# Performance work log

Hardware: AMD Instinct MI355X
Metric: run time of the kernel (lower is better)

## Reference

```python
import math
import jax, jax.numpy as jnp
from jax import lax
import numpy as np

D_MODEL = 1024
BATCH = 8
SEQ = 2048
DEPTH = 2

D_FF = 2816
HALF_STEP = 0.5
N_MOD = 9
EPS = 1e-6

SB_HEADS = 4
SB_DIM = 64
SB_BLOCK = 128
SB_W = SB_HEADS * SB_DIM

GDN_HEADS = 4
GDN_DK = 128
GDN_DV = 128
GDN_CONV = 4
GDN_CHUNK = 64
GDN_WK = GDN_HEADS * GDN_DK
GDN_WV = GDN_HEADS * GDN_DV

HG_HEADS = 4
HG_DK = 64
HG_DV = 64
HG_CHUNK = 64
HG_WK = HG_HEADS * HG_DK
HG_WV = HG_HEADS * HG_DV

D_MIX = SB_W + GDN_WV + HG_WV
IN_SIZES = (SB_W, SB_W, SB_W, GDN_WK, GDN_WK, GDN_WV, GDN_WV, GDN_HEADS, GDN_HEADS,
            HG_WK, HG_WK, HG_WV, HG_WV)
D_IN = sum(IN_SIZES)
SPLITS = tuple(int(s) for s in np.cumsum(IN_SIZES)[:-1])


def _rms_norm(x, gain):
    x32 = x.astype(jnp.float32)
    y = x32 * lax.rsqrt(jnp.mean(x32 * x32, axis=-1, keepdims=True) + EPS)
    return (y * gain.astype(jnp.float32)).astype(x.dtype)


def _l2_normalize(x):
    x32 = x.astype(jnp.float32)
    return x32 * lax.rsqrt(jnp.sum(x32 * x32, axis=-1, keepdims=True) + EPS)


def _modulate(h, shift, scale):
    return h * (1.0 + scale[:, None, :]) + shift[:, None, :]


def _swiglu(h, w_in, w_out):
    gate, up = jnp.split(h @ w_in, 2, axis=-1)
    return (jax.nn.silu(gate) * up) @ w_out


def _causal_depthwise_conv(x, w):
    return lax.conv_general_dilated(
        x, w[:, None, :].astype(x.dtype), window_strides=(1,),
        padding=((GDN_CONV - 1, 0),), dimension_numbers=('NWC', 'WIO', 'NWC'),
        feature_group_count=x.shape[-1])


def _to_chunks(x, chunk):
    b, t, h = x.shape[:3]
    x = x.reshape((b, t // chunk, chunk, h) + x.shape[3:])
    x = jnp.moveaxis(x, 3, 2)
    return jnp.moveaxis(x, 1, 0)


def _from_chunks(o):
    n, b, h, c, e = o.shape
    return o.transpose(1, 0, 3, 2, 4).reshape(b, n * c, h, e)


def _stick_breaking_attention(q, k, v):
    seq, d = q.shape[1], q.shape[3]
    q = q.transpose(0, 2, 1, 3).astype(jnp.float32)
    k = k.transpose(0, 2, 1, 3).astype(jnp.float32)
    v = v.transpose(0, 2, 1, 3).astype(jnp.float32)
    scale = d ** -0.5
    outs = []
    for blk in range(seq // SB_BLOCK):
        start = blk * SB_BLOCK
        end = start + SB_BLOCK
        qb = q[:, :, start:end]
        kb = k[:, :, :end]
        vb = v[:, :, :end]
        z = jnp.einsum('bhtd,bhsd->bhts', qb, kb) * scale
        t_idx = start + jnp.arange(SB_BLOCK)[:, None]
        s_idx = jnp.arange(end)[None, :]
        causal = s_idx < t_idx
        log_keep = jnp.where(causal, -jax.nn.softplus(z), 0.0)
        between = lax.cumsum(log_keep, axis=3, reverse=True) - log_keep
        log_w = jnp.where(causal, jax.nn.log_sigmoid(z) + between, -jnp.inf)
        outs.append(jnp.einsum('bhts,bhsd->bhtd', jnp.exp(log_w), vb))
    o = jnp.concatenate(outs, axis=2)
    return o.transpose(0, 2, 1, 3)


def _gated_delta_rule(q, k, v, log_a, beta):
    c = GDN_CHUNK
    dk, dv = q.shape[-1], v.shape[-1]
    q, k, v = (_to_chunks(t, c) for t in (q, k, v))
    log_a = _to_chunks(log_a, c)
    beta = _to_chunks(beta, c)
    g = jnp.cumsum(log_a, axis=-1)
    incl = jnp.tril(jnp.ones((c, c), dtype=bool))
    strict = jnp.tril(jnp.ones((c, c), dtype=bool), k=-1)
    decay = jnp.exp(jnp.where(incl, g[..., :, None] - g[..., None, :], -jnp.inf))
    k_beta = k * beta[..., None]
    a_kk = jnp.where(strict, jnp.einsum('nbhcd,nbhsd->nbhcs', k_beta, k) * decay, 0.0)
    eye = jnp.eye(c, dtype=jnp.float32)
    rhs = jnp.concatenate([v * beta[..., None], k_beta * jnp.exp(g)[..., None]], axis=-1)
    sol = lax.linalg.triangular_solve(eye + a_kk, rhs, left_side=True, lower=True,
                                      unit_diagonal=True)
    u, w = sol[..., :dv], sol[..., dv:]
    a_qk = jnp.einsum('nbhcd,nbhsd->nbhcs', q, k) * decay
    q_dec = q * jnp.exp(g)[..., None]
    k_dec = k * jnp.exp(g[..., -1:] - g)[..., None]
    chunk_decay = jnp.exp(g[..., -1])

    def step(state, xs):
        u_c, w_c, a_c, qd_c, kd_c, cd_c = xs
        v_new = u_c - jnp.einsum('bhcd,bhde->bhce', w_c, state)
        o = jnp.einsum('bhcd,bhde->bhce', qd_c, state) + jnp.einsum('bhcs,bhse->bhce', a_c, v_new)
        state = state * cd_c[..., None, None] + jnp.einsum('bhcd,bhce->bhde', kd_c, v_new)
        return state, o

    state0 = jnp.zeros(q.shape[1:3] + (dk, dv), jnp.float32)
    _, o = lax.scan(step, state0, (u, w, a_qk, q_dec, k_dec, chunk_decay))
    return _from_chunks(o)


def _hgrn2_recurrence(q, k, v, log_f):
    c = HG_CHUNK
    dk, dv = q.shape[-1], v.shape[-1]
    q, k, v, log_f = (_to_chunks(t, c) for t in (q, k, v, log_f))
    b = jnp.cumsum(log_f, axis=-2)
    incl = jnp.tril(jnp.ones((c, c), dtype=bool))[:, :, None]

    def step(state, xs):
        q_c, k_c, v_c, b_c = xs
        pair = jnp.exp(jnp.where(incl, b_c[..., :, None, :] - b_c[..., None, :, :], -jnp.inf))
        attn = jnp.einsum('bhtd,bhtsd,bhsd->bhts', q_c, pair, k_c)
        b_last = b_c[..., -1:, :]
        o = (jnp.einsum('bhtd,bhde->bhte', q_c * jnp.exp(b_c), state)
             + jnp.einsum('bhts,bhse->bhte', attn, v_c))
        state = (jnp.exp(b_last[..., 0, :])[..., None] * state
                 + jnp.einsum('bhsd,bhse->bhde', k_c * jnp.exp(b_last - b_c), v_c))
        return state, o

    state0 = jnp.zeros(q.shape[1:3] + (dk, dv), jnp.float32)
    _, o = lax.scan(step, state0, (q, k, v, b))
    return _from_chunks(o)


def _hybrid_mixer(h, w_in, conv_w, A_log, dt_bias, sb_gain, gdn_gain, hg_gain, lower_bound, w_out):
    bsz, seq, _ = h.shape
    f32 = jnp.float32
    proj = h @ w_in
    (sb_q, sb_k, sb_v, gd_q, gd_k, gd_v, gd_z, gd_b, gd_a,
     hg_q, hg_f, hg_i, hg_g) = jnp.split(proj, SPLITS, axis=-1)

    def heads(t, n):
        return t.reshape(bsz, seq, n, -1)

    o_sb = _stick_breaking_attention(heads(sb_q, SB_HEADS), heads(sb_k, SB_HEADS),
                                     heads(sb_v, SB_HEADS))
    o_sb = _rms_norm(o_sb, sb_gain).reshape(bsz, seq, SB_W)

    qkv = jax.nn.silu(_causal_depthwise_conv(jnp.concatenate([gd_q, gd_k, gd_v], axis=-1), conv_w))
    gq, gk, gv = jnp.split(qkv, [GDN_WK, 2 * GDN_WK], axis=-1)
    gq = _l2_normalize(heads(gq, GDN_HEADS)) * (GDN_DK ** -0.5)
    gk = _l2_normalize(heads(gk, GDN_HEADS))
    gv = heads(gv, GDN_HEADS).astype(f32)
    beta = jax.nn.sigmoid(gd_b.astype(f32))
    log_a = -jnp.exp(A_log.astype(f32)) * jax.nn.softplus(gd_a.astype(f32) + dt_bias.astype(f32))
    o_gd = _gated_delta_rule(gq, gk, gv, log_a, beta)
    o_gd = (_rms_norm(o_gd, gdn_gain) * jax.nn.silu(heads(gd_z, GDN_HEADS).astype(f32)))
    o_gd = o_gd.reshape(bsz, seq, GDN_WV)

    lb = lower_bound.astype(f32)
    f_pre = hg_f.astype(f32)
    log_f = jnp.logaddexp(jnp.log(lb), jnp.log1p(-lb) + jax.nn.log_sigmoid(f_pre))
    k_in = (1.0 - lb) * jax.nn.sigmoid(-f_pre)
    q_c = jax.nn.silu(hg_q.astype(f32))
    o_hg = _hgrn2_recurrence(heads(q_c, HG_HEADS), heads(k_in, HG_HEADS),
                             heads(hg_i.astype(f32), HG_HEADS), heads(log_f, HG_HEADS))
    o_hg = (_rms_norm(o_hg, hg_gain) * jax.nn.silu(heads(hg_g, HG_HEADS).astype(f32)))
    o_hg = o_hg.reshape(bsz, seq, HG_WV)

    o = jnp.concatenate([o_sb.astype(f32), o_gd, o_hg], axis=-1).astype(h.dtype)
    return o @ w_out


def setup_inputs(seed: int = 0) -> dict:
    key = jax.random.key(seed)
    ks = jax.random.split(key, 24)

    def nrm(k, shape, scale):
        return jax.random.normal(k, shape, jnp.float32) * scale

    def gain(k, shape):
        return 1.0 + nrm(k, shape, 0.02)

    dt = jnp.exp(jax.random.uniform(ks[10], (DEPTH, GDN_HEADS), jnp.float32,
                                    minval=math.log(1e-3), maxval=math.log(1e-1)))
    return {
        'x': nrm(ks[0], (BATCH, SEQ, D_MODEL), 1.0),
        'c': nrm(ks[1], (BATCH, D_MODEL), 1.0),
        'ffn1_norm': gain(ks[2], (DEPTH, D_MODEL)),
        'ffn1_w_in': nrm(ks[3], (DEPTH, D_MODEL, 2 * D_FF), D_MODEL ** -0.5),
        'ffn1_w_out': nrm(ks[4], (DEPTH, D_FF, D_MODEL), D_FF ** -0.5),
        'mix_norm': gain(ks[5], (DEPTH, D_MODEL)),
        'mix_w_in': nrm(ks[6], (DEPTH, D_MODEL, D_IN), D_MODEL ** -0.5),
        'gdn_conv_w': nrm(ks[7], (DEPTH, GDN_CONV, GDN_WK * 2 + GDN_WV), GDN_CONV ** -0.5),
        'gdn_A_log': jnp.log(jax.random.uniform(ks[8], (DEPTH, GDN_HEADS), jnp.float32,
                                                minval=1.0, maxval=16.0)),
        'gdn_dt_bias': dt + jnp.log(-jnp.expm1(-dt)),
        'sb_out_norm': gain(ks[11], (DEPTH, SB_DIM)),
        'gdn_out_norm': gain(ks[12], (DEPTH, GDN_DV)),
        'hg_out_norm': gain(ks[13], (DEPTH, HG_DV)),
        'hg_lb_logits': nrm(ks[14], (DEPTH, HG_WK), 0.1),
        'mix_w_out': nrm(ks[15], (DEPTH, D_MIX, D_MODEL), D_MIX ** -0.5),
        'ffn2_norm': gain(ks[16], (DEPTH, D_MODEL)),
        'ffn2_w_in': nrm(ks[17], (DEPTH, D_MODEL, 2 * D_FF), D_MODEL ** -0.5),
        'ffn2_w_out': nrm(ks[18], (DEPTH, D_FF, D_MODEL), D_FF ** -0.5),
        'ada_w': nrm(ks[19], (DEPTH, D_MODEL, N_MOD * D_MODEL), 0.5 * D_MODEL ** -0.5),
        'ada_b': nrm(ks[20], (DEPTH, N_MOD * D_MODEL), 0.01),
        'final_norm': gain(ks[21], (D_MODEL,)),
    }


def reference(x, c, ffn1_norm, ffn1_w_in, ffn1_w_out, mix_norm, mix_w_in, gdn_conv_w,
              gdn_A_log, gdn_dt_bias, sb_out_norm, gdn_out_norm, hg_out_norm, hg_lb_logits,
              mix_w_out, ffn2_norm, ffn2_w_in, ffn2_w_out, ada_w, ada_b, final_norm):
    lb_cum = jnp.cumsum(jax.nn.softmax(hg_lb_logits.astype(jnp.float32), axis=0), axis=0)
    lower_bounds = lb_cum - lb_cum[0:1]
    c_act = jax.nn.silu(c)
    bsz = x.shape[0]
    for layer in range(DEPTH):
        mod = (c_act @ ada_w[layer] + ada_b[layer]).reshape(bsz, N_MOD, D_MODEL)
        m = [mod[:, i] for i in range(N_MOD)]
        h = _modulate(_rms_norm(x, ffn1_norm[layer]), m[0], m[1])
        x = x + HALF_STEP * m[2][:, None, :] * _swiglu(h, ffn1_w_in[layer], ffn1_w_out[layer])
        h = _modulate(_rms_norm(x, mix_norm[layer]), m[3], m[4])
        y = _hybrid_mixer(h, mix_w_in[layer], gdn_conv_w[layer], gdn_A_log[layer],
                          gdn_dt_bias[layer], sb_out_norm[layer], gdn_out_norm[layer],
                          hg_out_norm[layer], lower_bounds[layer], mix_w_out[layer])
        x = x + m[5][:, None, :] * y
        h = _modulate(_rms_norm(x, ffn2_norm[layer]), m[6], m[7])
        x = x + HALF_STEP * m[8][:, None, :] * _swiglu(h, ffn2_w_in[layer], ffn2_w_out[layer])
    return _rms_norm(x, final_norm)
```

## Files before the change

kernel.hip:

```cpp
#include <hip/hip_runtime.h>
#include <hip/hip_cooperative_groups.h>
#include <cstdio>
#include <cstdint>
namespace cg = cooperative_groups;
#ifndef PROBE
#define PROBE 0
#endif
__device__ __forceinline__ int tid_l() { int t = threadIdx.x; asm volatile("" : "+v"(t)); return t; }
namespace pg8 {
#define PG8_LAS __attribute__((address_space(3)))
typedef unsigned short bf16_t;
typedef short bf16x8 __attribute__((ext_vector_type(8)));
typedef float f32x4 __attribute__((ext_vector_type(4)));
typedef unsigned u32x4 __attribute__((ext_vector_type(4)));
constexpr int BM = 256, BK = 64, HALF = 128, HTB = HALF * BK * 2  , STAGE_BYTES = 8 * HTB, NXCD = 8, WGM = 8;

__host__ __device__ __forceinline__ int lds_byte(int r, int c) { const int st = (r >> 4) * 2 + (c >> 5), rr = r & 15, cc = c & 31, ob = rr * 64 + cc * 2; return st * 1024 + (ob ^ (((ob >> 9) & 1) << 5)); }
__host__ __device__ __forceinline__ void stage_rc(int b, int& R, int& C) { const int st = b / 1024, sb = b % 1024, swz = sb ^ (((sb >> 9) & 1) << 5); R = (st >> 1) * 16 + swz / 64; C = (st & 1) * 32 + (swz % 64) / 2; }
__host__ __device__ __forceinline__ int perm32(int rho) { const int n = rho >> 4, i = rho & 15; return 8 * (i >> 2) + 4 * n + (i & 3); }

struct Unit { int pm, pn; };
struct Gemm { const bf16_t* A; const bf16_t* Bt; int M, N, K; };

struct StaticOrder {
// ... 158 lines not shown
        }
        if constexpr (ALIGN_EPI) { if (wr == 0) PG8_BAR; }
        if constexpr (!Epi::AFTER_DRAIN) { E(acc, cur, wr, wc, fr, fq); S.done(cur); }
        if (!has_next) break;
#pragma unroll
        for (int a = 0; a < 2; ++a)
#pragma unroll
            for (int b = 0; b < 2; ++b)
#pragma unroll
                for (int m = 0; m < 4; ++m)
#pragma unroll
                    for (int n = 0; n < 2; ++n) acc[a][b][m][n] = (f32x4){0.f, 0.f, 0.f, 0.f};
        cur = nxt; cA = nA; cB = nB; ++ui;
        if constexpr (ALIGN_EPI) { if (wr == 1) PG8_BAR; }
    }
    PG8_WAIT_V(0);
    if constexpr (!ALIGN_EPI) { if (wr == 0) PG8_BAR; }
    PG8_BAR;
    if constexpr (Epi::AFTER_DRAIN) { E.fused(acc, cur, wr, wc, fr, fq, lds, wid, lane); S.done(cur); }
#undef PG8_SA
#undef PG8_SB
#undef PG8_STAGE
#undef PG8_LDA
#undef PG8_LDB
#undef PG8_MMA
#undef PG8_WAIT_V
#undef PG8_WAIT_L
#undef PG8_BAR
#undef PG8_SCHED
}
}
#define LAS __attribute__((address_space(3)))
typedef unsigned short bf16;
typedef float f32x4 __attribute__((ext_vector_type(4)));
typedef float f32x2 __attribute__((ext_vector_type(2)));
typedef unsigned u32x4 __attribute__((ext_vector_type(4)));
typedef unsigned u32x2 __attribute__((ext_vector_type(2)));

constexpr int D = 1024, BATCH = 8, SEQ = 2048, M = BATCH * SEQ, DFF = 2816, NMODC = 9 * 1024, DIN = 3848, NPROJ = 3840;
constexpr int NWAVES = 8, NTHR = 512;
constexpr float EPS = 1e-6f;
constexpr int PC_SBQ = 0, PC_SBK = 256, PC_SBV = 512, PC_GQ = 768, PC_GZ = 2304, PC_HQ = 2816, PC_HF = 3072, PC_HI = 3328, PC_HG = 3584;
constexpr size_t MiB = 1u << 20;
constexpr size_t WS_MOD = 0, MOD_BYTES = (size_t)2 * 8 * NMODC * 4, WS_BAR = 768 * 1024, WS_TASK = 800 * 1024, ZERO_BYTES = 1 * MiB;
constexpr size_t WS_BA = 1 * MiB, WS_GS = 2 * MiB, WS_W1IN = 3 * MiB, WS_W1OUT = 14 * MiB, WS_WMI = 20 * MiB, WS_WMO = 28 * MiB, WS_W2IN = 30 * MiB, WS_W2OUT = 41 * MiB;
constexpr size_t WS_H = 47 * MiB, WS_PROJ = 79 * MiB, WS_QD = 199 * MiB, WS_W = 215 * MiB, WS_U = 231 * MiB, WS_OMIX = 247 * MiB, WS_KDT = 263 * MiB, WS_AQK = 279 * MiB, WS_VT = 287 * MiB, WS_CD = 295 * MiB, WS_P3 = 296 * MiB, WS_END = 304 * MiB;
constexpr int LDS_BYTES = 147456;

struct Params { const float* in[21]; float* out; unsigned char* ws; };

__device__ __forceinline__ float bflo(unsigned u) { return __uint_as_float(u << 16); }
__device__ __forceinline__ float bfhi(unsigned u) { return __uint_as_float(u & 0xffff0000u); }
typedef __bf16 bf16x2v_t __attribute__((ext_vector_type(2)));
__device__ __forceinline__ unsigned pk2(float lo, float hi) { const f32x2 v = {lo, hi}; return __builtin_bit_cast(unsigned, __builtin_convertvector(v, bf16x2v_t)); }
__device__ __forceinline__ unsigned f2bf(float f) { return pk2(f, 0.f) & 0xffffu; }
__device__ __forceinline__ float wave_sum(float v) {
#pragma unroll
    for (int o = 1; o < 64; o <<= 1) v += __shfl_xor(v, o);
    return v;
}
template <int CTRL> __device__ __forceinline__ float dpp_mov(float x) { return __int_as_float(__builtin_amdgcn_update_dpp(0, __float_as_int(x), CTRL, 0xF, 0xF, false)); }
__device__ __forceinline__ float rlane(float x, int l) { return __uint_as_float(__builtin_amdgcn_readlane(__float_as_uint(x), l)); }
__device__ __forceinline__ float wave_sum_fast(float x) {
    x += dpp_mov<0xB1>(x); x += dpp_mov<0x4E>(x); x += dpp_mov<0x141>(x); x += dpp_mov<0x140>(x);
    return (rlane(x, 0) + rlane(x, 16)) + (rlane(x, 32) + rlane(x, 48));
}
__device__ __forceinline__ float silu(float g) { return g * __builtin_amdgcn_rcpf(1.0f + __expf(-g)); }
__device__ __forceinline__ float softplus_precise(float x) { return fmaxf(x, 0.f) + log1pf(expf(-fabsf(x))); }

__device__ __forceinline__ void phase_ada(const Params& p, LAS unsigned char* lds) {
    LAS float* sc = (LAS float*)lds;
    const float* c = p.in[1];
    for (int i = tid_l(); i < 8 * 1024; i += NTHR) { const float v = c[i]; sc[i] = v / (1.0f + expf(-v)); }
    __syncthreads();
    float* MOD = (float*)(p.ws + WS_MOD);
    for (int item = blockIdx.x; item < 288; item += gridDim.x) {
        const int l = item / 144, r = item % 144, cgp = r >> 3, ks = r & 7;
        const int n = cgp * 512 + tid_l();
        const float* W = p.in[18] + (size_t)l * 1024 * NMODC + n;
        float acc[8];
#pragma unroll
        for (int b = 0; b < 8; ++b) acc[b] = 0.f;
        for (int k = ks * 128; k < ks * 128 + 128; ++k) { const float w = W[(size_t)k * NMODC];
#pragma unroll
            for (int b = 0; b < 8; ++b) acc[b] += sc[b * 1024 + k] * w; }
        const float bias = (ks == 0) ? p.in[19][l * NMODC + n] : 0.f;
#pragma unroll
        for (int b = 0; b < 8; ++b) atomicAdd(&MOD[(size_t)(l * 8 + b) * NMODC + n], acc[b] + bias);
    }
    __syncthreads();
}

__device__ __forceinline__ void transpose_item(const float* W, int Nsrc, int K, int k0, int nsrc0, bf16* WT, int drow0, LAS float* scr, int lane) {
#pragma unroll 8
    for (int i = 0; i < 32; ++i) { const int kk = 2 * i + (lane >> 5); scr[kk * 33 + (lane & 31)] = W[(size_t)(k0 + kk) * Nsrc + nsrc0 + (lane & 31)]; }
    asm volatile("s_waitcnt lgkmcnt(0)" ::: "memory");
    const int c = lane & 7;
#pragma unroll
    for (int j = 0; j < 4; ++j) { const int n = (lane >> 3) + 8 * j; const LAS float* s = scr + (8 * c) * 33 + n;
        u32x4 o; o.x = pk2(s[0 * 33], s[1 * 33]); o.y = pk2(s[2 * 33], s[3 * 33]); o.z = pk2(s[4 * 33], s[5 * 33]); o.w = pk2(s[6 * 33], s[7 * 33]);
        *(u32x4*)(WT + (size_t)(drow0 + n) * K + k0 + 8 * c) = o; }
    asm volatile("s_waitcnt lgkmcnt(0)" ::: "memory");
}
__device__ __forceinline__ void phase_convert(const Params& p, int l, LAS unsigned char* lds) {
    const int tid_ = tid_l(); const int wave = __builtin_amdgcn_readfirstlane(tid_ >> 6), lane = tid_ & 63;
    LAS float* scr = (LAS float*)(lds + wave * 16384);
    const int gw = blockIdx.x * NWAVES + wave, NGW = gridDim.x * NWAVES;
    unsigned char* ws = p.ws;
    constexpr int I_IN = 16 * 176, I_OUT = 44 * 32, I_MI = 16 * 120, I_MO = 16 * 32;
    constexpr int NITEMS = 2 * (I_IN + I_OUT) + I_MI + I_MO;
    for (int it = gw; it < NITEMS; it += NGW) {
        int r = it;
        if (r < I_IN || (r >= I_IN + I_OUT + I_MI + I_MO && r < 2 * I_IN + I_OUT + I_MI + I_MO)) {
            const bool second = r >= I_IN; if (second) r -= I_IN + I_OUT + I_MI + I_MO;
            const float* W = (second ? p.in[16] : p.in[3]) + (size_t)l * 1024 * 2 * DFF;
            bf16* WT = (bf16*)(ws + (second ? WS_W2IN : WS_W1IN));
            const int kb = r / 176, nb = r % 176, dn0 = nb * 32, pn = dn0 >> 8, bj = (dn0 >> 7) & 1, j = dn0 & 127;
            transpose_item(W, 2 * DFF, 1024, kb * 64, bj * DFF + pn * 128 + j, WT, dn0, scr, lane);
            continue;
        }
        r -= I_IN;
        if (r < I_OUT) { const float* W = p.in[4] + (size_t)l * DFF * 1024; transpose_item(W, 1024, DFF, (r / 32) * 64, (r % 32) * 32, (bf16*)(ws + WS_W1OUT), (r % 32) * 32, scr, lane); continue; }
        r -= I_OUT;
        if (r < I_MI) { const float* W = p.in[6] + (size_t)l * 1024 * DIN; const int dn0 = (r % 120) * 32; transpose_item(W, DIN, 1024, (r / 120) * 64, dn0 < 2816 ? dn0 : dn0 + 8, (bf16*)(ws + WS_WMI), dn0, scr, lane); continue; }
        r -= I_MI;
        if (r < I_MO) { const float* W = p.in[14] + (size_t)l * 1024 * 1024; transpose_item(W, 1024, 1024, (r / 32) * 64, (r % 32) * 32, (bf16*)(ws + WS_WMO), (r % 32) * 32, scr, lane); continue; }
        r -= I_MO; r -= I_IN;
        { const float* W = p.in[17] + (size_t)l * DFF * 1024; transpose_item(W, 1024, DFF, (r / 32) * 64, (r % 32) * 32, (bf16*)(ws + WS_W2OUT), (r % 32) * 32, scr, lane); }
    }
}

template <bool WITH_BA>
__device__ __forceinline__ void phase_norm(const float* X, const float* gain, const float* shiftp, const float* scalep, bf16* H,
                                           const float* wmi, float* BAout, LAS unsigned char* lds) {
    const int tid_ = tid_l(); const int wave = __builtin_amdgcn_readfirstlane(tid_ >> 6), lane = tid_ & 63;
    LAS float* wba = (LAS float*)lds;
    if (WITH_BA) {
        for (int i = tid_; i < 1024 * 8; i += NTHR) wba[i] = wmi[(size_t)(i >> 3) * DIN + 2816 + (i & 7)];
        __syncthreads();
    }
    const int gw = blockIdx.x * NWAVES + wave, NGW = gridDim.x * NWAVES;
    for (int rg = gw; rg < M / 8; rg += NGW) {
        const int b = (rg * 8) >> 11;
        f32x4 gp[4], sh[4];
#pragma unroll
        for (int j = 0; j < 4; ++j) { const int col = 256 * j + 4 * lane;
            const f32x4 g = *(const f32x4*)(gain + col), s = *(const f32x4*)(scalep + (size_t)b * NMODC + col);
            gp[j] = g * (1.0f + s); sh[j] = *(const f32x4*)(shiftp + (size_t)b * NMODC + col); }
        for (int i = 0; i < 8; ++i) {
            const int m = rg * 8 + i;
            f32x4 v[4]; float ss = 0.f;
#pragma unroll
            for (int j = 0; j < 4; ++j) { v[j] = *(const f32x4*)(X + (size_t)m * D + 256 * j + 4 * lane); ss += (v[j].x * v[j].x + v[j].y * v[j].y) + (v[j].z * v[j].z + v[j].w * v[j].w); }
            const float rstd = __builtin_amdgcn_rsqf(wave_sum(ss) * (1.0f / D) + EPS);
#pragma unroll
            for (int j = 0; j < 4; ++j) { v[j] = v[j] * rstd * gp[j] + sh[j];
                u32x2 o; o.x = pk2(v[j].x, v[j].y); o.y = pk2(v[j].z, v[j].w);
                *(u32x2*)(H + (size_t)m * D + 256 * j + 4 * lane) = o; }
            if (WITH_BA) {
                float acc[8];
#pragma unroll
                for (int q = 0; q < 8; ++q) acc[q] = 0.f;
#pragma unroll
                for (int j = 0; j < 4; ++j)
#pragma unroll
                    for (int e = 0; e < 4; ++e) { const int k = 256 * j + 4 * lane + e; const f32x4 w0 = *(const LAS f32x4*)(wba + k * 8), w1 = *(const LAS f32x4*)(wba + k * 8 + 4); const float hv = v[j][e];
                        acc[0] += hv * w0.x; acc[1] += hv * w0.y; acc[2] += hv * w0.z; acc[3] += hv * w0.w; acc[4] += hv * w1.x; acc[5] += hv * w1.y; acc[6] += hv * w1.z; acc[7] += hv * w1.w; }
#pragma unroll
                for (int q = 0; q < 8; ++q) acc[q] = wave_sum(acc[q]);
                if (lane == 0) { *(f32x4*)(BAout + (size_t)m * 8) = (f32x4){acc[0], acc[1], acc[2], acc[3]}; *(f32x4*)(BAout + (size_t)m * 8 + 4) = (f32x4){acc[4], acc[5], acc[6], acc[7]}; }
            }
        }
    }
    if (WITH_BA) __syncthreads();
}

__device__ __forceinline__ void phase_final(float* X, const float* gain) {
    const int tid_ = tid_l(); const int wave = __builtin_amdgcn_readfirstlane(tid_ >> 6), lane = tid_ & 63;
    const int gw = blockIdx.x * NWAVES + wave, NGW = gridDim.x * NWAVES;
    f32x4 g[4];
#pragma unroll
    for (int j = 0; j < 4; ++j) g[j] = *(const f32x4*)(gain + 256 * j + 4 * lane);
    for (int m = gw; m < M; m += NGW) {
        f32x4 v[4]; float ss = 0.f;
#pragma unroll
        for (int j = 0; j < 4; ++j) { v[j] = *(const f32x4*)(X + (size_t)m * D + 256 * j + 4 * lane); ss += (v[j].x * v[j].x + v[j].y * v[j].y) + (v[j].z * v[j].z + v[j].w * v[j].w); }
        const float rstd = __builtin_amdgcn_rsqf(wave_sum(ss) * (1.0f / D) + EPS);
#pragma unroll
        for (int j = 0; j < 4; ++j) *(f32x4*)(X + (size_t)m * D + 256 * j + 4 * lane) = v[j] * rstd * g[j];
    }
}

#define LDS_BARRIER() do { asm volatile("s_waitcnt lgkmcnt(0)" ::: "memory"); __builtin_amdgcn_s_barrier(); asm volatile("" ::: "memory"); } while (0)
typedef short bf16x8_t __attribute__((ext_vector_type(8)));
__device__ __forceinline__ void phase_prep(const Params& p, int l, LAS unsigned char* lds) {
    const int tid_ = tid_l(); const int wave = __builtin_amdgcn_readfirstlane(tid_ >> 6), lane = tid_ & 63;
    const int gw = blockIdx.x * NWAVES + wave, NGW = gridDim.x * NWAVES;
    const bf16* PROJ = (const bf16*)(p.ws + WS_PROJ); const float* BA = (const float*)(p.ws + WS_BA);
    {
        LAS bf16* tile = (LAS bf16*)(lds + wave * 16384); bf16* VT = (bf16*)(p.ws + WS_VT);
        for (int item = gw; item < 1024; item += NGW) {
            const int bh = item >> 5, tb = item & 31, b = bh >> 2, h = bh & 3; const size_t mt = (size_t)b * SEQ + tb * 64;
            for (int r = 0; r < 64; ++r) tile[r * 66 + lane] = PROJ[(mt + r) * NPROJ + PC_SBV + h * 64 + lane];
            asm volatile("s_waitcnt lgkmcnt(0)" ::: "memory");
            for (int d = 0; d < 64; ++d) VT[((size_t)bh * 64 + d) * SEQ + tb * 64 + lane] = tile[lane * 66 + d];
            asm volatile("s_waitcnt lgkmcnt(0)" ::: "memory");
        }
        __syncthreads();
    }
    bf16* QD = (bf16*)(p.ws + WS_QD); bf16* Wg = (bf16*)(p.ws + WS_W); bf16* Ug = (bf16*)(p.ws + WS_U);
    bf16* KDT = (bf16*)(p.ws + WS_KDT); bf16* AQK = (bf16*)(p.ws + WS_AQK); float* CD = (float*)(p.ws + WS_CD);
    const float* cw = p.in[7] + (size_t)l * 4 * 1536; const float* A_log = p.in[8] + l * 4; const float* dtb = p.in[9] + l * 4;
    LAS bf16* Kb = (LAS bf16*)lds; LAS bf16* Qb = Kb + 64 * 136; LAS bf16* Vb = Qb + 64 * 136;
    LAS float* Akk = (LAS float*)(lds + 3 * 17408);
    LAS float* s_la = Akk + 64 * 68; LAS float* s_beta = s_la + 64; LAS float* s_g = s_beta + 64; LAS float* s_eg = s_g + 64;
    const int g = lane >> 4, c = lane & 15;
    for (int unit = blockIdx.x; unit < 1024; unit += gridDim.x) {
        const int bh = unit >> 5, n = unit & 31, b = bh >> 2, h = bh & 3; const size_t m0 = (size_t)b * SEQ + n * 64;
#pragma unroll 2
        for (int i = 0; i < 8; ++i) {
            const int r = wave * 8 + i, t = n * 64 + r, cq = h * 128 + 2 * lane; const size_t m = m0 + r;
            float q0 = 0.f, q1 = 0.f, k0 = 0.f, k1 = 0.f, v0 = 0.f, v1 = 0.f;
#pragma unroll
            for (int j = 0; j < 4; ++j) {
                if (t - 3 + j >= 0) {
                    const bf16* row = PROJ + (m - 3 + j) * NPROJ + PC_GQ + cq;
                    const unsigned uq = *(const unsigned*)row, uk = *(const unsigned*)(row + 512), uv = *(const unsigned*)(row + 1024);
                    const f32x2 wq = *(const f32x2*)(cw + j * 1536 + cq), wk = *(const f32x2*)(cw + j * 1536 + 512 + cq), wv = *(const f32x2*)(cw + j * 1536 + 1024 + cq);
                    q0 += wq.x * bflo(uq); q1 += wq.y * bfhi(uq); k0 += wk.x * bflo(uk); k1 += wk.y * bfhi(uk); v0 += wv.x * bflo(uv); v1 += wv.y * bfhi(uv);
                }
            }
            q0 = silu(q0); q1 = silu(q1); k0 = silu(k0); k1 = silu(k1); v0 = silu(v0); v1 = silu(v1);
            const float sq = wave_sum_fast(q0 * q0 + q1 * q1), sk = wave_sum_fast(k0 * k0 + k1 * k1);
            const float rq = (__builtin_amdgcn_rsqf(sq + EPS)) * 0.08838834764831845f, rk = __builtin_amdgcn_rsqf(sk + EPS);
            *(LAS unsigned*)(Qb + r * 136 + 2 * lane) = pk2(q0 * rq, q1 * rq); *(LAS unsigned*)(Kb + r * 136 + 2 * lane) = pk2(k0 * rk, k1 * rk); *(LAS unsigned*)(Vb + r * 136 + 2 * lane) = pk2(v0, v1);
            if (lane == 0) {
                s_beta[r] = 1.0f / (1.0f + expf(-BA[m * 8 + h]));
                s_la[r] = -expf(A_log[h]) * softplus_precise(BA[m * 8 + 4 + h] + dtb[h]);
            }
        }
        LDS_BARRIER();
        if (wave == 0) { float x = s_la[lane];
#pragma unroll
            for (int o = 1; o < 64; o <<= 1) { const float tmp = __shfl_up(x, o); if (lane >= o) x += tmp; }
            s_g[lane] = x; s_eg[lane] = expf(x); }
        LDS_BARRIER();
        for (int q = 0; q < 4; ++q) {
            const int idx = wave * 4 + q; const bool isQK = idx >= 16; const int ti = (idx >> 2) & 3, tj = idx & 3;
            f32x4 acc = (f32x4){0.f, 0.f, 0.f, 0.f};
            if (tj <= ti) {
                const LAS bf16* X = isQK ? Qb : Kb;
#pragma unroll
                for (int ks = 0; ks < 4; ++ks) { const bf16x8_t a = *(const LAS bf16x8_t*)(X + (16 * ti + c) * 136 + 32 * ks + 8 * g), bb = *(const LAS bf16x8_t*)(Kb + (16 * tj + c) * 136 + 32 * ks + 8 * g);
                    acc = __builtin_amdgcn_mfma_f32_16x16x32_bf16(a, bb, acc, 0, 0, 0); }
            }
#pragma unroll
            for (int i = 0; i < 4; ++i) { const int row = 16 * ti + 4 * g + i, col = 16 * tj + c;
                const float dec = (col <= row) ? __expf(s_g[row] - s_g[col]) : 0.f;
                if (isQK) AQK[((size_t)unit * 64 + row) * 64 + col] = (bf16)f2bf(dec * acc[i]);
                else Akk[col * 68 + row] = (col < row) ? s_beta[row] * dec * acc[i] : 0.f; }
        }
        LDS_BARRIER();
        if (wave < 4) {
            const bool isW = wave >= 2; const int col = tid_ & 127;
            const LAS bf16* src = isW ? Kb : Vb; bf16* dst = (isW ? Wg : Ug) + m0 * 512 + h * 128 + col;
            float X[64];
            int lz; asm volatile("v_mov_b32 %0, 0" : "=v"(lz));
            const LAS float* Ak = Akk + lz; const LAS float* sb_ = s_beta + lz; const LAS float* se_ = s_eg + lz;
#pragma unroll
            for (int i = 0; i < 64; ++i) { X[i] = sb_[i] * (isW ? se_[i] : 1.0f) * __uint_as_float((unsigned)src[i * 136 + col] << 16);
                if ((i & 7) == 7) asm volatile("" : "+v"(X[i - 7]), "+v"(X[i - 6]), "+v"(X[i - 5]), "+v"(X[i - 4]), "+v"(X[i - 3]), "+v"(X[i - 2]), "+v"(X[i - 1]), "+v"(X[i]) :: "memory"); }
#pragma unroll
            for (int j = 0; j < 63; ++j) {
                const float xj = X[j];
                *dst = (bf16)f2bf(xj); dst += 512; asm volatile("" : "+v"(dst));
#pragma unroll
                for (int i4 = (j >> 2) << 2; i4 < 64; i4 += 4) { const f32x4 a = *(const LAS f32x4*)(Ak + j * 68 + i4);
                    X[i4] -= a.x * xj; X[i4 + 1] -= a.y * xj; X[i4 + 2] -= a.z * xj; X[i4 + 3] -= a.w * xj; }
                if ((j & 1) == 1) asm volatile("" ::: "memory");
            }
            *dst = (bf16)f2bf(X[63]);
        } else {
            const int t2 = tid_ - 256;
            for (int idx = t2; idx < 64 * 64; idx += 256) { const int r = idx >> 6, dp = idx & 63; const unsigned u = *(const LAS unsigned*)(Qb + r * 136 + 2 * dp); const float e = s_eg[r];
                *(unsigned*)(QD + (m0 + r) * 512 + h * 128 + 2 * dp) = pk2(bflo(u) * e, bfhi(u) * e); }
            const int cc = t2 & 63; const float kd = __expf(s_g[63] - s_g[cc]);
            for (int d = t2 >> 6; d < 128; d += 4) KDT[((size_t)unit * 128 + d) * 64 + cc] = (bf16)f2bf(__uint_as_float((unsigned)Kb[cc * 136 + d] << 16) * kd);
            if (t2 == 0) CD[unit] = s_eg[63];
        }
        LDS_BARRIER();
    }
}

template <bool DUMMY>
__device__ __forceinline__ void gdn_scan_block(const Params& p, int l, int unit, LAS unsigned char* lds) {
    const int tid_ = tid_l(); const int w = __builtin_amdgcn_readfirstlane(tid_ >> 6), lane = tid_ & 63, g = lane >> 4, c = lane & 15;
    const int bh = unit >> 1, eh = unit & 1, b = bh >> 2, h = bh & 3, te = w & 3, rh = w >> 2;
    LAS bf16* ST = (LAS bf16*)lds; LAS bf16* Wb = ST + 64 * 136; LAS bf16* QDb = Wb + 64 * 136; LAS bf16* KDTb = QDb + 64 * 136;
    LAS bf16* AQb = KDTb + 128 * 72; LAS bf16* vnT = AQb + 64 * 72 + w * (16 * 72); LAS bf16* Ub = AQb + 64 * 72 + 8 * 16 * 72;
    const bf16* QD = (const bf16*)(p.ws + WS_QD); const bf16* Wg = (const bf16*)(p.ws + WS_W); const bf16* Ug = (const bf16*)(p.ws + WS_U);
    const bf16* KDT = (const bf16*)(p.ws + WS_KDT); const bf16* AQK = (const bf16*)(p.ws + WS_AQK); const float* CD = (const float*)(p.ws + WS_CD);
    bf16* Uraw = (bf16*)(p.ws + (DUMMY ? WS_KDT : WS_U));
    for (int i = tid_; i < 64 * 136 / 2; i += NTHR) ((LAS unsigned*)ST)[i] = 0u;
    f32x4 S[4];
#pragma unroll
    for (int j = 0; j < 4; ++j) S[j] = (f32x4){0.f, 0.f, 0.f, 0.f};
    u32x4 rW[2], rQ[2], rK[2], rA, rU; float cdn;
#define GDN_FETCH(n_) do { const size_t m0_ = (size_t)b * SEQ + (n_) * 64; const size_t unit_ = (size_t)bh * 32 + (n_); \
        _Pragma("unroll") for (int k_ = 0; k_ < 2; ++k_) { const int idx_ = tid_ + NTHR * k_; const size_t go_ = (m0_ + (idx_ >> 4)) * 512 + h * 128 + 8 * (idx_ & 15); \
            rW[k_] = *(const u32x4*)(Wg + go_); rQ[k_] = *(const u32x4*)(QD + go_); \
            rK[k_] = *(const u32x4*)(KDT + (unit_ * 128 + (idx_ >> 3)) * 64 + 8 * (idx_ & 7)); } \
        rU = *(const u32x4*)(Ug + (m0_ + (tid_ >> 3)) * 512 + h * 128 + 64 * eh + 8 * (tid_ & 7)); \
        rA = *(const u32x4*)(AQK + (unit_ * 64 + (tid_ >> 3)) * 64 + 8 * (tid_ & 7)); cdn = CD[unit_]; } while (0)
#define LDSFENCE() asm volatile("s_waitcnt lgkmcnt(0)" ::: "memory")
    GDN_FETCH(0);
    for (int n = 0; n < 32; ++n) {
        const size_t m0 = (size_t)b * SEQ + n * 64;
#pragma unroll
        for (int k = 0; k < 2; ++k) { const int idx = tid_ + NTHR * k; const int lo = (idx >> 4) * 136 + 8 * (idx & 15);
            *(LAS u32x4*)(Wb + lo) = rW[k]; *(LAS u32x4*)(QDb + lo) = rQ[k];
            *(LAS u32x4*)(KDTb + (idx >> 3) * 72 + 8 * (idx & 7)) = rK[k]; }
        *(LAS u32x4*)(Ub + (tid_ >> 3) * 72 + 8 * (tid_ & 7)) = rU;
        *(LAS u32x4*)(AQb + (tid_ >> 3) * 72 + 8 * (tid_ & 7)) = rA;
        const float cd = cdn;
        LDS_BARRIER();
        if (n + 1 < 32) GDN_FETCH(n + 1);
        bf16x8_t stf[4], af[4][4];
#pragma unroll
        for (int ks = 0; ks < 4; ++ks) stf[ks] = *(const LAS bf16x8_t*)(ST + (16 * te + c) * 136 + 32 * ks + 8 * g);
#pragma unroll
        for (int tc = 0; tc < 4; ++tc)
#pragma unroll
            for (int ks = 0; ks < 4; ++ks) af[tc][ks] = *(const LAS bf16x8_t*)(Wb + (16 * tc + c) * 136 + 32 * ks + 8 * g);
        float uv[4][4];
#pragma unroll
        for (int tc = 0; tc < 4; ++tc)
#pragma unroll
            for (int i = 0; i < 4; ++i) uv[tc][i] = __uint_as_float((unsigned)Ub[(16 * tc + 4 * g + i) * 72 + 16 * te + c] << 16);
        LDSFENCE();
#pragma unroll
        for (int tc = 0; tc < 4; ++tc) {
            f32x4 acc = (f32x4){0.f, 0.f, 0.f, 0.f};
#pragma unroll
            for (int ks = 0; ks < 4; ++ks) acc = __builtin_amdgcn_mfma_f32_16x16x32_bf16(af[tc][ks], stf[ks], acc, 0, 0, 0);
            u32x2 o; o.x = pk2(uv[tc][0] - acc[0], uv[tc][1] - acc[1]); o.y = pk2(uv[tc][2] - acc[2], uv[tc][3] - acc[3]);
            *(LAS u32x2*)(vnT + c * 72 + 16 * tc + 4 * g) = o;
        }
        bf16x8_t vf[2], qf[2][2];
#pragma unroll
        for (int t2 = 0; t2 < 2; ++t2)
#pragma unroll
            for (int ks = 0; ks < 4; ++ks) af[t2][ks] = *(const LAS bf16x8_t*)(QDb + (16 * (2 * rh + t2) + c) * 136 + 32 * ks + 8 * g);
#pragma unroll
        for (int t2 = 0; t2 < 2; ++t2)
#pragma unroll
            for (int ks = 0; ks < 2; ++ks) qf[t2][ks] = *(const LAS bf16x8_t*)(AQb + (16 * (2 * rh + t2) + c) * 72 + 32 * ks + 8 * g);
#pragma unroll
        for (int ks = 0; ks < 2; ++ks) vf[ks] = *(const LAS bf16x8_t*)(vnT + c * 72 + 32 * ks + 8 * g);
        LDSFENCE();
        f32x4 ot[2];
#pragma unroll
        for (int t2 = 0; t2 < 2; ++t2) {
            f32x4 acc = (f32x4){0.f, 0.f, 0.f, 0.f};
#pragma unroll
            for (int ks = 0; ks < 4; ++ks) acc = __builtin_amdgcn_mfma_f32_16x16x32_bf16(af[t2][ks], stf[ks], acc, 0, 0, 0);
#pragma unroll
            for (int ks = 0; ks < 2; ++ks) acc = __builtin_amdgcn_mfma_f32_16x16x32_bf16(qf[t2][ks], vf[ks], acc, 0, 0, 0);
            ot[t2] = acc;
        }
#pragma unroll
        for (int t2 = 0; t2 < 2; ++t2)
#pragma unroll
            for (int i = 0; i < 4; ++i) Uraw[(m0 + 16 * (2 * rh + t2) + 4 * g + i) * 512 + h * 128 + 64 * eh + 16 * te + c] = (bf16)f2bf(ot[t2][i]);
        bf16x8_t kf[4][2];
#pragma unroll
        for (int j = 0; j < 4; ++j)
#pragma unroll
            for (int ks = 0; ks < 2; ++ks) kf[j][ks] = *(const LAS bf16x8_t*)(KDTb + (16 * (4 * rh + j) + c) * 72 + 32 * ks + 8 * g);
        LDSFENCE();
#pragma unroll
        for (int j = 0; j < 4; ++j) {
            f32x4 acc = S[j] * cd;
#pragma unroll
            for (int ks = 0; ks < 2; ++ks) acc = __builtin_amdgcn_mfma_f32_16x16x32_bf16(kf[j][ks], vf[ks], acc, 0, 0, 0);
            S[j] = acc;
        }
        LDS_BARRIER();
#pragma unroll
        for (int j = 0; j < 4; ++j) { u32x2 o; o.x = pk2(S[j][0], S[j][1]); o.y = pk2(S[j][2], S[j][3]);
            *(LAS u32x2*)(ST + (16 * te + c) * 136 + 16 * (4 * rh + j) + 4 * g) = o; }
        LDS_BARRIER();
    }
#undef LDSFENCE
#undef GDN_FETCH
}

__device__ __forceinline__ void hgrn_scan_block(const Params& p, int l, int unit, LAS unsigned char* lds) {
    const int tid_ = tid_l(); const int w = __builtin_amdgcn_readfirstlane(tid_ >> 6), lane = tid_ & 63, tt = (lane >> 1) & 15, dd = lane & 1;
    const int bh = unit >> 2, dq = unit & 3, b = bh >> 2, h = bh & 3; const size_t m0 = (size_t)b * SEQ;
    LAS float* coef = (LAS float*)lds + w * (16 * 8);
    LAS float* part = (LAS float*)(lds + 4096);
    LAS bf16* vst = (LAS bf16*)(lds + 4096 + 65536);
    LAS bf16* qst = vst + 2 * 128 * 64;
    LAS bf16* fst = qst + 2 * 128 * 16;
    const bf16* PROJ = (const bf16*)(p.ws + WS_PROJ);
    bf16* OUT = dq == 0 ? (bf16*)(p.ws + WS_H) + m0 * D + 768 + h * 64 + lane
              : (dq == 3 ? (bf16*)(p.ws + WS_P3) : (bf16*)(p.ws + WS_OMIX) + (size_t)(dq - 1) * M * 256) + m0 * 256 + h * 64 + lane;
    const int opitch = dq ? 256 : D;
    const int dcol = h * 64 + 16 * dq + 2 * w + dd;
    float lb = 0.f;
    if (l == 1) lb = 1.0f / (1.0f + expf(p.in[13][dcol] - p.in[13][256 + dcol]));
    f32x2 S2 = (f32x2){0.f, 0.f};
    u32x4 rv[2], rq;
    const bf16* gq = PROJ + m0 * NPROJ + (tid_ < 256 ? PC_HQ : PC_HF) + h * 64 + 16 * dq + 8 * (tid_ & 1);
#define HG_FETCH(sg_) do { const size_t t0_ = (size_t)(sg_) * 128; \
        _Pragma("unroll") for (int k_ = 0; k_ < 2; ++k_) { const int idx_ = tid_ + NTHR * k_; rv[k_] = *(const u32x4*)(PROJ + (m0 + t0_ + (idx_ >> 3)) * NPROJ + PC_HI + h * 64 + 8 * (idx_ & 7)); } \
        rq = *(const u32x4*)(gq + (t0_ + ((tid_ & 255) >> 1)) * NPROJ); } while (0)
#define HG_STAGE(sb_) do { \
        _Pragma("unroll") for (int k_ = 0; k_ < 2; ++k_) { const int idx_ = tid_ + NTHR * k_; *(LAS u32x4*)(vst + (sb_) * 128 * 64 + (idx_ >> 3) * 64 + 8 * (idx_ & 7)) = rv[k_]; } \
        *(LAS u32x4*)((tid_ < 256 ? qst : fst) + (sb_) * 128 * 16 + ((tid_ & 255) >> 1) * 16 + 8 * (tid_ & 1)) = rq; } while (0)
    unsigned ypend[2] = {0u, 0u};
    HG_FETCH(0);
    HG_STAGE(0);
    LDS_BARRIER();
    for (int sg = 0; sg < SEQ / 128; ++sg) {
        const int sb = sg & 1;
        if (sg + 1 < SEQ / 128) HG_FETCH(sg + 1);
        for (int g8 = 0; g8 < 8; ++g8) {
            const int grp = sg * 8 + g8, buf = grp & 1, r0 = g8 * 16;
            if (grp > 0) {
#pragma unroll
                for (int k = 0; k < 2; ++k) OUT[(size_t)((grp - 1) * 16 + 2 * w + k) * opitch] = (bf16)ypend[k];
// ... 308 lines not shown
```

Baseline: 2.504 ms.

## Batch loads in prep phase: conv row window, V transpose, and Akk rows

The GDN prep phase now loads the 11-row input window and the conv weights once per wave instead of reloading 4 rows and weights for each output row. The V transpose batches 16 global loads before its LDS stores, and the triangular solve prefetches each Akk row into registers before the update. The RMS norm reductions switch to wave_sum_fast. The intent is to cut redundant global and LDS traffic and expose memory-level parallelism, at the cost of higher register pressure and possible spilling.

```diff
diff --git a/kernel.hip b/kernel.hip
--- a/kernel.hip
+++ b/kernel.hip
@@ -334,7 +334,7 @@
             f32x4 v[4]; float ss = 0.f;
 #pragma unroll
             for (int j = 0; j < 4; ++j) { v[j] = *(const f32x4*)(X + (size_t)m * D + 256 * j + 4 * lane); ss += (v[j].x * v[j].x + v[j].y * v[j].y) + (v[j].z * v[j].z + v[j].w * v[j].w); }
-            const float rstd = __builtin_amdgcn_rsqf(wave_sum(ss) * (1.0f / D) + EPS);
+            const float rstd = __builtin_amdgcn_rsqf(wave_sum_fast(ss) * (1.0f / D) + EPS);
 #pragma unroll
             for (int j = 0; j < 4; ++j) { v[j] = v[j] * rstd * gp[j] + sh[j];
                 u32x2 o; o.x = pk2(v[j].x, v[j].y); o.y = pk2(v[j].z, v[j].w);
@@ -367,7 +367,7 @@
         f32x4 v[4]; float ss = 0.f;
 #pragma unroll
         for (int j = 0; j < 4; ++j) { v[j] = *(const f32x4*)(X + (size_t)m * D + 256 * j + 4 * lane); ss += (v[j].x * v[j].x + v[j].y * v[j].y) + (v[j].z * v[j].z + v[j].w * v[j].w); }
-        const float rstd = __builtin_amdgcn_rsqf(wave_sum(ss) * (1.0f / D) + EPS);
+        const float rstd = __builtin_amdgcn_rsqf(wave_sum_fast(ss) * (1.0f / D) + EPS);
 #pragma unroll
         for (int j = 0; j < 4; ++j) *(f32x4*)(X + (size_t)m * D + 256 * j + 4 * lane) = v[j] * rstd * g[j];
     }
@@ -383,8 +383,14 @@
         LAS bf16* tile = (LAS bf16*)(lds + wave * 16384); bf16* VT = (bf16*)(p.ws + WS_VT);
         for (int item = gw; item < 1024; item += NGW) {
             const int bh = item >> 5, tb = item & 31, b = bh >> 2, h = bh & 3; const size_t mt = (size_t)b * SEQ + tb * 64;
-            for (int r = 0; r < 64; ++r) tile[r * 66 + lane] = PROJ[(mt + r) * NPROJ + PC_SBV + h * 64 + lane];
+#pragma unroll
+            for (int r0 = 0; r0 < 64; r0 += 16) { unsigned tv[16];
+#pragma unroll
+                for (int r = 0; r < 16; ++r) tv[r] = PROJ[(mt + r0 + r) * NPROJ + PC_SBV + h * 64 + lane];
+#pragma unroll
+                for (int r = 0; r < 16; ++r) tile[(r0 + r) * 66 + lane] = (bf16)tv[r]; }
             asm volatile("s_waitcnt lgkmcnt(0)" ::: "memory");
+#pragma unroll 16
             for (int d = 0; d < 64; ++d) VT[((size_t)bh * 64 + d) * SEQ + tb * 64 + lane] = tile[lane * 66 + d];
             asm volatile("s_waitcnt lgkmcnt(0)" ::: "memory");
         }
@@ -399,19 +405,22 @@
     const int g = lane >> 4, c = lane & 15;
     for (int unit = blockIdx.x; unit < 1024; unit += gridDim.x) {
         const int bh = unit >> 5, n = unit & 31, b = bh >> 2, h = bh & 3; const size_t m0 = (size_t)b * SEQ + n * 64;
-#pragma unroll 2
+        const int cq = h * 128 + 2 * lane;
+        f32x2 cwq[4], cwk[4], cwv[4];
+#pragma unroll
+        for (int j = 0; j < 4; ++j) { cwq[j] = *(const f32x2*)(cw + j * 1536 + cq); cwk[j] = *(const f32x2*)(cw + j * 1536 + 512 + cq); cwv[j] = *(const f32x2*)(cw + j * 1536 + 1024 + cq); }
+        unsigned xq[11], xk[11], xv[11];
+#pragma unroll
+        for (int rr = 0; rr < 11; ++rr) { const int r_ = wave * 8 - 3 + rr;
+            if (n * 64 + r_ >= 0) { const bf16* row = PROJ + (size_t)((long)m0 + r_) * NPROJ + PC_GQ + cq; xq[rr] = *(const unsigned*)row; xk[rr] = *(const unsigned*)(row + 512); xv[rr] = *(const unsigned*)(row + 1024); }
+            else { xq[rr] = 0u; xk[rr] = 0u; xv[rr] = 0u; } }
+#pragma unroll
         for (int i = 0; i < 8; ++i) {
-            const int r = wave * 8 + i, t = n * 64 + r, cq = h * 128 + 2 * lane; const size_t m = m0 + r;
+            const int r = wave * 8 + i; const size_t m = m0 + r;
             float q0 = 0.f, q1 = 0.f, k0 = 0.f, k1 = 0.f, v0 = 0.f, v1 = 0.f;
 #pragma unroll
-            for (int j = 0; j < 4; ++j) {
-                if (t - 3 + j >= 0) {
-                    const bf16* row = PROJ + (m - 3 + j) * NPROJ + PC_GQ + cq;
-                    const unsigned uq = *(const unsigned*)row, uk = *(const unsigned*)(row + 512), uv = *(const unsigned*)(row + 1024);
-                    const f32x2 wq = *(const f32x2*)(cw + j * 1536 + cq), wk = *(const f32x2*)(cw + j * 1536 + 512 + cq), wv = *(const f32x2*)(cw + j * 1536 + 1024 + cq);
-                    q0 += wq.x * bflo(uq); q1 += wq.y * bfhi(uq); k0 += wk.x * bflo(uk); k1 += wk.y * bfhi(uk); v0 += wv.x * bflo(uv); v1 += wv.y * bfhi(uv);
-                }
-            }
+            for (int j = 0; j < 4; ++j) { const unsigned uq = xq[i + j], uk = xk[i + j], uv = xv[i + j];
+                q0 += cwq[j].x * bflo(uq); q1 += cwq[j].y * bfhi(uq); k0 += cwk[j].x * bflo(uk); k1 += cwk[j].y * bfhi(uk); v0 += cwv[j].x * bflo(uv); v1 += cwv[j].y * bfhi(uv); }
             q0 = silu(q0); q1 = silu(q1); k0 = silu(k0); k1 = silu(k1); v0 = silu(v0); v1 = silu(v1);
             const float sq = wave_sum_fast(q0 * q0 + q1 * q1), sk = wave_sum_fast(k0 * k0 + k1 * k1);
             const float rq = (__builtin_amdgcn_rsqf(sq + EPS)) * 0.08838834764831845f, rk = __builtin_amdgcn_rsqf(sk + EPS);
@@ -454,12 +463,15 @@
                 if ((i & 7) == 7) asm volatile("" : "+v"(X[i - 7]), "+v"(X[i - 6]), "+v"(X[i - 5]), "+v"(X[i - 4]), "+v"(X[i - 3]), "+v"(X[i - 2]), "+v"(X[i - 1]), "+v"(X[i]) :: "memory"); }
 #pragma unroll
             for (int j = 0; j < 63; ++j) {
+                f32x4 arow[16];
+#pragma unroll
+                for (int i4 = (j >> 2) << 2; i4 < 64; i4 += 4) arow[i4 >> 2] = *(const LAS f32x4*)(Ak + j * 68 + i4);
                 const float xj = X[j];
                 *dst = (bf16)f2bf(xj); dst += 512; asm volatile("" : "+v"(dst));
-#pragma unroll
-                for (int i4 = (j >> 2) << 2; i4 < 64; i4 += 4) { const f32x4 a = *(const LAS f32x4*)(Ak + j * 68 + i4);
+                asm volatile("s_waitcnt lgkmcnt(0)" ::: "memory");
+#pragma unroll
+                for (int i4 = (j >> 2) << 2; i4 < 64; i4 += 4) { const f32x4 a = arow[i4 >> 2];
                     X[i4] -= a.x * xj; X[i4 + 1] -= a.y * xj; X[i4 + 2] -= a.z * xj; X[i4 + 3] -= a.w * xj; }
-                if ((j & 1) == 1) asm volatile("" ::: "memory");
             }
             *dst = (bf16)f2bf(X[63]);
         } else {
```

After: 2.371 ms. 5.3% less time.
